# Kernel optimization log

Hardware: AMD Instinct MI355X
Metric: run time of the kernel (lower is better)

The kernel has to match this reference:

```python
"""Hybrid decoder layer stack: parallel head groups (Hymba-style) over a DSA-style sparse attention
branch (lightning indexer + top-k gathered keys, T5 relative bias) and a DeepSeek-V3-style
multi-head latent attention branch (low-rank q/kv, decoupled rotary key). Each branch is
SiLU-gated Mamba-block style; branch outputs are concatenated and sent through one output
projection; DeepNorm post-LayerNorm residual. 16 learned meta tokens are prepended and dropped.

Inputs:  x (BATCH, SEQ, D_MODEL) float32, plus parameters (per-layer ones stacked on a DEPTH axis).
Output:  (BATCH, SEQ, D_MODEL).
"""
import math
import jax, jax.numpy as jnp
from jax import lax
import numpy as np

D_MODEL = 1024
BATCH = 4
SEQ = 4096
DEPTH = 1

N_META = 16
BLOCK_Q = 128
A_HEADS = 8
A_HEAD_DIM = 64
A_WIDTH = A_HEADS * A_HEAD_DIM
IDX_HEADS = 8
IDX_DIM = 64
TOPK_MAX = 256
B_HEADS = 8
B_NOPE = 64
B_ROPE = 32
B_V = 64
B_WIDTH = B_HEADS * B_V
Q_LORA = 256
KV_LORA = 128
ROPE_THETA = 10000.0
REL_BUCKETS = 32
REL_MAX_DIST = 128
D_MIX = A_WIDTH + B_WIDTH
IN_SPLITS = (
    A_WIDTH,
    A_WIDTH,
    A_WIDTH,
    A_WIDTH,
    IDX_HEADS * IDX_DIM,
    IDX_DIM,
    IDX_HEADS,
    Q_LORA,
    KV_LORA,
    B_ROPE,
    B_WIDTH,
)
D_IN = sum(IN_SPLITS)
IN_OFFSETS = tuple(int(v) for v in np.cumsum(IN_SPLITS)[:-1])
ALPHA = (2.0 * DEPTH) ** 0.25
BETA = (8.0 * DEPTH) ** -0.25
LN_EPS = 1e-5
RMS_EPS = 1e-6
NEG = float(np.finfo(np.float32).min)


def layer_norm(x, g, b):
    x32 = x.astype(jnp.float32)
    mu = jnp.mean(x32, axis=-1, keepdims=True)
    var = jnp.mean(jnp.square(x32 - mu), axis=-1, keepdims=True)
    y = (x32 - mu) * lax.rsqrt(var + LN_EPS)
    return (y * g.astype(jnp.float32) + b.astype(jnp.float32)).astype(x.dtype)


def rms_norm(x, g):
    x32 = x.astype(jnp.float32)
    y = x32 * lax.rsqrt(jnp.mean(jnp.square(x32), axis=-1, keepdims=True) + RMS_EPS)
    return (y * g.astype(jnp.float32)).astype(x.dtype)


def apply_rope(x, cos, sin):
    x32 = x.astype(jnp.float32)
    half = x.shape[-1] // 2
    x1, x2 = x32[..., :half], x32[..., half:]
    return jnp.concatenate([x1 * cos - x2 * sin, x2 * cos + x1 * sin], axis=-1).astype(x.dtype)


def t5_bucket(dist):
    max_exact = REL_BUCKETS // 2
    d = jnp.maximum(dist, 0)
    d_f = jnp.maximum(d, 1).astype(jnp.float32)
    large = max_exact + (jnp.log(d_f / max_exact) / math.log(REL_MAX_DIST / max_exact)
                         * (REL_BUCKETS - max_exact)).astype(jnp.int32)
    large = jnp.minimum(large, REL_BUCKETS - 1)
    return jnp.where(d < max_exact, d, large)


def hybrid_layer(h, w_in, w_uq, q_norm_g, w_ukv, kv_norm_g, rel_bias, w_out, ln_g, ln_b,
                 cos, sin, topk, n_blk):
    B, Lp, _ = h.shape
    proj = h @ w_in
    (qa, ka, va, ga, qi, ki, wi, cq, ckv, kpe, gb) = jnp.split(proj, IN_OFFSETS, axis=-1)

    qa = qa.reshape(B, Lp, A_HEADS, A_HEAD_DIM)
    ka = ka.reshape(B, Lp, A_HEADS, A_HEAD_DIM)
    va = va.reshape(B, Lp, A_HEADS, A_HEAD_DIM)
    qi = qi.reshape(B, Lp, IDX_HEADS, IDX_DIM)
    wi = wi * (IDX_HEADS ** -0.5)

    qb = (rms_norm(cq, q_norm_g) @ w_uq).reshape(B, Lp, B_HEADS, B_NOPE + B_ROPE)
    q_nope, q_pe = qb[..., :B_NOPE], qb[..., B_NOPE:]
    q_pe = apply_rope(q_pe, cos[:, None, :], sin[:, None, :])
    kvb = (rms_norm(ckv, kv_norm_g) @ w_ukv).reshape(B, Lp, B_HEADS, B_NOPE + B_V)
    k_nope, vb = kvb[..., :B_NOPE], kvb[..., B_NOPE:]
    k_pe = apply_rope(kpe, cos, sin)

    scale_a = A_HEAD_DIM ** -0.5
    scale_i = IDX_DIM ** -0.5
    scale_b = (B_NOPE + B_ROPE) ** -0.5
    s_pos = jnp.arange(Lp, dtype=jnp.int32)
    bidx = jnp.arange(B)[:, None, None]

    def block(i):
        q0 = i * BLOCK_Q
        t_pos = q0 + jnp.arange(BLOCK_Q, dtype=jnp.int32)
        causal = s_pos[None, :] <= t_pos[:, None]
        sl = lambda a: lax.dynamic_slice_in_dim(a, q0, BLOCK_Q, axis=1)

        rel = jnp.einsum('bqhd,bkd->bqhk', sl(qi), ki,
                         preferred_element_type=jnp.float32) * scale_i
        idx_score = jnp.einsum('bqhk,bqh->bqk', jax.nn.relu(rel),
                               sl(wi).astype(jnp.float32))
        idx_score = jnp.where(s_pos[None, None, :] < N_META, jnp.inf, idx_score)
        idx_score = jnp.where(causal[None], idx_score, -jnp.inf)
        _, sel = lax.top_k(idx_score, topk)
        valid = sel <= t_pos[None, :, None]
        k_sel = ka[bidx, sel]
        v_sel = va[bidx, sel]
        la = jnp.einsum('bqhd,bqkhd->bqhk', sl(qa), k_sel,
                        preferred_element_type=jnp.float32) * scale_a
        bias = rel_bias[t5_bucket(t_pos[None, :, None] - sel)].astype(jnp.float32)
        la = la + jnp.transpose(bias, (0, 1, 3, 2))
        la = jnp.where(valid[:, :, None, :], la, NEG)
        pa = jax.nn.softmax(la, axis=-1).astype(v_sel.dtype)
        oa = jnp.einsum('bqhk,bqkhd->bqhd', pa, v_sel).reshape(B, BLOCK_Q, A_WIDTH)

        lb = (jnp.einsum('bqhd,bkhd->bhqk', sl(q_nope), k_nope, preferred_element_type=jnp.float32)
              + jnp.einsum('bqhr,bkr->bhqk', sl(q_pe), k_pe, preferred_element_type=jnp.float32)) * scale_b
        lb = jnp.where(causal[None, None], lb, NEG)
        pb = jax.nn.softmax(lb, axis=-1).astype(vb.dtype)
        ob = jnp.einsum('bhqk,bkhd->bqhd', pb, vb).reshape(B, BLOCK_Q, B_WIDTH)
        return oa, ob

    oa, ob = lax.map(block, jnp.arange(n_blk, dtype=jnp.int32))
    oa = jnp.transpose(oa, (1, 0, 2, 3)).reshape(B, Lp, A_WIDTH)
    ob = jnp.transpose(ob, (1, 0, 2, 3)).reshape(B, Lp, B_WIDTH)

    mixed = jnp.concatenate([oa * jax.nn.silu(ga), ob * jax.nn.silu(gb)], axis=-1)
    out = mixed @ w_out
    return layer_norm(ALPHA * h + out, ln_g, ln_b)


def setup_inputs(seed: int = 0) -> dict:
    key = jax.random.key(seed)
    ks = jax.random.split(key, 16)
    f32 = jnp.float32
    nrm = lambda k, shape: jax.random.normal(k, shape, dtype=f32)
    return {
        "x": nrm(ks[0], (BATCH, SEQ, D_MODEL)),
        "meta_tokens": nrm(ks[1], (N_META, D_MODEL)),
        "ln_emb_g": 1.0 + 0.02 * nrm(ks[2], (D_MODEL,)),
        "ln_emb_b": 0.02 * nrm(ks[3], (D_MODEL,)),
        "w_in": nrm(ks[4], (DEPTH, D_MODEL, D_IN)) * D_MODEL ** -0.5,
        "w_uq": nrm(ks[5], (DEPTH, Q_LORA, B_HEADS * (B_NOPE + B_ROPE))) * Q_LORA ** -0.5,
        "q_norm_g": 1.0 + 0.02 * nrm(ks[6], (DEPTH, Q_LORA)),
        "w_ukv": nrm(ks[7], (DEPTH, KV_LORA, B_HEADS * (B_NOPE + B_V))) * KV_LORA ** -0.5,
        "kv_norm_g": 1.0 + 0.02 * nrm(ks[8], (DEPTH, KV_LORA)),
        "rel_bias": 0.2 * nrm(ks[9], (REL_BUCKETS, A_HEADS)),
        "w_out": nrm(ks[10], (DEPTH, D_MIX, D_MODEL)) * (D_MIX ** -0.5) * BETA,
        "ln_post_g": 1.0 + 0.02 * nrm(ks[11], (DEPTH, D_MODEL)),
        "ln_post_b": 0.02 * nrm(ks[12], (DEPTH, D_MODEL)),
    }


def reference(x, meta_tokens, ln_emb_g, ln_emb_b, w_in, w_uq, q_norm_g, w_ukv, kv_norm_g,
              rel_bias, w_out, ln_post_g, ln_post_b):
    B, S, D = x.shape
    L = N_META + S
    n_blk = -(-L // BLOCK_Q)
    Lp = n_blk * BLOCK_Q
    topk = min(TOPK_MAX, S // 4)

    meta = jnp.broadcast_to(meta_tokens[None].astype(x.dtype), (B, N_META, D))
    h = jnp.concatenate([meta, x], axis=1)
    h = layer_norm(h, ln_emb_g, ln_emb_b)
    h = jnp.pad(h, ((0, 0), (0, Lp - L), (0, 0)))

    pos = jnp.arange(Lp, dtype=jnp.float32)
    inv_freq = ROPE_THETA ** (-jnp.arange(0, B_ROPE, 2, dtype=jnp.float32) / B_ROPE)
    ang = pos[:, None] * inv_freq[None, :]
    cos, sin = jnp.cos(ang), jnp.sin(ang)

    for l in range(DEPTH):
        h = hybrid_layer(h, w_in[l], w_uq[l], q_norm_g[l], w_ukv[l], kv_norm_g[l], rel_bias,
                         w_out[l], ln_post_g[l], ln_post_b[l], cos, sin, topk, n_blk)
    return h[:, N_META:N_META + S, :]
```

## Files before the change

### kernel.hip

```cpp
#include <hip/hip_runtime.h>
#include <cstdio>
#include <cstdint>
#include <cmath>

constexpr int BATCH = 4, SEQ = 4096, DM = 1024, NMETA = 16;
constexpr int LTOK = NMETA + SEQ;
constexpr int LP = 4160;
constexpr int MROWS = BATCH * LP;
constexpr int MQ = BATCH * SEQ;
constexpr int DIN = 3560, DINP = 3584;
constexpr int OFF_QA = 0, OFF_KA = 512, OFF_VA = 1024, OFF_GA = 1536, OFF_QI = 2048, OFF_KI = 2560, OFF_WI = 2624,
              OFF_CQ = 2632, OFF_CKV = 2888, OFF_KPE = 3016, OFF_GB = 3048;
constexpr int KMLA = 384, NMLA = 1792;
constexpr int TOPK = 256, KSEL = TOPK - NMETA;
constexpr int NW64 = LP / 64;
constexpr float LN_EPS = 1e-5f, RMS_EPS = 1e-6f;
constexpr float ALPHA = 1.189207115002721f;

constexpr size_t MiB = 1u << 20;
constexpr size_t WS_CTL = 0;
constexpr size_t WS_WIN = 2 * MiB;
constexpr size_t WS_WMLA = 9 * MiB;
constexpr size_t WS_WOUT = 11 * MiB;
constexpr size_t WS_KPER = 13 * MiB;
constexpr size_t WS_BM = 15 * MiB;
constexpr size_t WS_CQKVN = 24 * MiB;
constexpr size_t WS_XN = 37 * MiB;
constexpr size_t WS_QKVB = 70 * MiB;
constexpr size_t WS_P = 127 * MiB;
constexpr size_t WS_END = 241 * MiB;

typedef unsigned short bf16;
typedef unsigned long long u64;
typedef unsigned v4u __attribute__((ext_vector_type(4)));
typedef float f32x4 __attribute__((ext_vector_type(4)));

__device__ __forceinline__ float bf2f(bf16 v) { return __uint_as_float((unsigned)v << 16); }
__device__ __forceinline__ unsigned f2bf(float f) { unsigned u = __float_as_uint(f); return (u + 0x7fffu + ((u >> 16) & 1u)) >> 16; }
__device__ __forceinline__ unsigned pk2(float lo, float hi) { return f2bf(lo) | (f2bf(hi) << 16); }
__device__ __forceinline__ float wave_sum(float v) {
#pragma unroll
    for (int o = 1; o < 64; o <<= 1) v += __shfl_xor(v, o);
    return v;
}
__device__ __forceinline__ float wave_max(float v) {
#pragma unroll
    for (int o = 1; o < 64; o <<= 1) v = fmaxf(v, __shfl_xor(v, o));
    return v;
}
__device__ __forceinline__ int wave_isum(int v) {
#pragma unroll
    for (int o = 1; o < 64; o <<= 1) v += __shfl_xor(v, o);
    return v;
}
__device__ __forceinline__ int t5_bucket(int d) {
    if (d < 16) return d < 0 ? 0 : d;
    return 16 + (d >= 19) + (d >= 21) + (d >= 24) + (d >= 27) + (d >= 31) + (d >= 35) + (d >= 40) + (d >= 46) + (d >= 52) + (d >= 59) + (d >= 67) + (d >= 77) + (d >= 87) + (d >= 99) + (d >= 113);
}
__device__ __forceinline__ unsigned fkey(float f) { unsigned u = __float_as_uint(f); return (u & 0x80000000u) ? ~u : (u | 0x80000000u); }

struct Args {
    const float* in[13];
    float* out;
    unsigned char* ws;
    float inv_freq[16];
    int ph_lo, ph_hi;
};

struct Frame {
    int tid, lane, wave, G, bid;
    const float *x, *meta, *lne_g, *lne_b, *w_in, *w_uq, *qn_g, *w_ukv, *kvn_g, *rel_bias, *w_out, *lnp_g, *lnp_b;
    float* out;
    bf16 *Win_t, *Wmla_t, *Wout_t, *KPER, *CQKVN, *XN, *MIX, *QKVB, *P;
    u64* BM;
    float* Z;
};

template <class F> __device__ __forceinline__ void transpose_tile(F src, bf16* dst, int ldk, int n0, int k0, float* scr, int tid) {
    const int ty = tid >> 6, tx = tid & 63;
#pragma unroll
    for (int i = 0; i < 8; ++i) { const int k = ty + 8 * i; scr[k * 65 + tx] = src(k0 + k, n0 + tx); }
    __syncthreads();
    const int nn = tid >> 3, kc = tid & 7;
    v4u o; o.x = pk2(scr[(8 * kc + 0) * 65 + nn], scr[(8 * kc + 1) * 65 + nn]); o.y = pk2(scr[(8 * kc + 2) * 65 + nn], scr[(8 * kc + 3) * 65 + nn]);
    o.z = pk2(scr[(8 * kc + 4) * 65 + nn], scr[(8 * kc + 5) * 65 + nn]); o.w = pk2(scr[(8 * kc + 6) * 65 + nn], scr[(8 * kc + 7) * 65 + nn]);
    *(v4u*)(dst + (size_t)(n0 + nn) * ldk + k0 + 8 * kc) = o;
    __syncthreads();
}
__device__ __forceinline__ void ph_prologue(const Frame& F, float* lds) {
    constexpr int I_IN = (DINP / 64) * (DM / 64), I_MLA = (NMLA / 64) * (KMLA / 64), I_OUT = (DM / 64) * (DM / 64);
    for (int it = F.bid; it < I_IN + I_MLA + I_OUT; it += F.G) {
        if (it < I_IN) {
            const int n0 = (it / (DM / 64)) * 64, k0 = (it % (DM / 64)) * 64; const float* w = F.w_in;
            transpose_tile([=](int k, int n) { return n < DIN ? w[(size_t)k * DIN + n] : 0.f; }, F.Win_t, DM, n0, k0, lds, F.tid);
        } else if (it < I_IN + I_MLA) {
            const int r = it - I_IN, n0 = (r / (KMLA / 64)) * 64, k0 = (r % (KMLA / 64)) * 64;
// ... 26 lines not shown
        const float rstd = 1.f / sqrtf(wave_sum(s2) * (1.f / DM) + LN_EPS);
#pragma unroll
        for (int j = 0; j < 4; ++j) {
            const f32x4 g = ((const f32x4*)F.lne_g)[F.lane + 64 * j], bb = ((const f32x4*)F.lne_b)[F.lane + 64 * j];
            const f32x4 y = v[j] * rstd * g + bb;
            o8[64 * j] = (unsigned long long)pk2(y.x, y.y) | ((unsigned long long)pk2(y.z, y.w) << 32);
        }
    }
}

__device__ __forceinline__ void ph_rms(const Frame& F, const float* inv_freq) {
    const int gw = F.bid * 8 + F.wave, NGW = F.G * 8, lane = F.lane;
    for (int m = gw; m < MROWS; m += NGW) {
        const bf16* pr = F.P + (size_t)m * DINP; const int p = m % LP;
        const unsigned long long cq4 = *(const unsigned long long*)(pr + OFF_CQ + 4 * lane);
        const unsigned ckv2 = *(const unsigned*)(pr + OFF_CKV + 2 * lane);
        float c[4] = {bf2f((bf16)(cq4 & 0xffff)), bf2f((bf16)((cq4 >> 16) & 0xffff)), bf2f((bf16)((cq4 >> 32) & 0xffff)), bf2f((bf16)(cq4 >> 48))};
        float d[2] = {bf2f((bf16)(ckv2 & 0xffff)), bf2f((bf16)(ckv2 >> 16))};
        const float sq = wave_sum(c[0] * c[0] + c[1] * c[1] + c[2] * c[2] + c[3] * c[3]), skv = wave_sum(d[0] * d[0] + d[1] * d[1]);
        const float rq = 1.f / sqrtf(sq * (1.f / 256.f) + RMS_EPS), rkv = 1.f / sqrtf(skv * (1.f / 128.f) + RMS_EPS);
        bf16* o = F.CQKVN + (size_t)m * KMLA;
        *(unsigned long long*)(o + 4 * lane) = (unsigned long long)pk2(c[0] * rq, c[1] * rq) | ((unsigned long long)pk2(c[2] * rq, c[3] * rq) << 32);
        *(unsigned*)(o + 256 + 2 * lane) = pk2(d[0] * rkv, d[1] * rkv);
        if (lane < 16) {
            const float x1 = bf2f(pr[OFF_KPE + lane]), x2 = bf2f(pr[OFF_KPE + 16 + lane]);
            const float ang = (float)p * inv_freq[lane]; const float cs = cosf(ang), sn = sinf(ang);
            F.KPER[(size_t)m * 32 + lane] = (bf16)f2bf(x1 * cs - x2 * sn); F.KPER[(size_t)m * 32 + 16 + lane] = (bf16)f2bf(x2 * cs + x1 * sn);
        }
    }
}

__device__ __forceinline__ void ph_final(const Frame& F) {
    const int gw = F.bid * 8 + F.wave, NGW = F.G * 8, lane = F.lane;
    for (int m = gw; m < MQ; m += NGW) {
        const f32x4* xr = (const f32x4*)(F.x + (size_t)m * DM) + lane; const f32x4* zr = (const f32x4*)(F.Z + (size_t)m * DM) + lane;
        f32x4 v[4]; float s = 0.f;
#pragma unroll
        for (int j = 0; j < 4; ++j) { v[j] = xr[64 * j]; s += (v[j].x + v[j].y) + (v[j].z + v[j].w); }
        const float mean = wave_sum(s) * (1.f / DM); float s2 = 0.f;
#pragma unroll
        for (int j = 0; j < 4; ++j) { v[j] = v[j] - mean; s2 += (v[j].x * v[j].x + v[j].y * v[j].y) + (v[j].z * v[j].z + v[j].w * v[j].w); }
        const float rstd = 1.f / sqrtf(wave_sum(s2) * (1.f / DM) + LN_EPS);
        float t = 0.f;
#pragma unroll
        for (int j = 0; j < 4; ++j) {
            const f32x4 g = ((const f32x4*)F.lne_g)[lane + 64 * j], bb = ((const f32x4*)F.lne_b)[lane + 64 * j];
// ... 201 lines not shown
namespace att {
#define ALAS __attribute__((address_space(3)))
typedef short bf16x8 __attribute__((ext_vector_type(8)));
typedef short s16x4 __attribute__((ext_vector_type(4)));
typedef float f32x16 __attribute__((ext_vector_type(16)));
typedef unsigned u32x4 __attribute__((ext_vector_type(4)));
constexpr int KSLOT = 12288, VSLOT = 8192, KOFF = 0, VOFF = 2 * KSLOT, TABOFF = VOFF + 2 * VSLOT, SCROFF = TABOFF + 512, ATT_LDS = SCROFF + 8 * 128;
constexpr float LOG2E = 1.4426950408889634f;
__device__ __forceinline__ s16x4 vtr(const ALAS unsigned char* p) { return __builtin_bit_cast(s16x4, __builtin_amdgcn_ds_read_tr16_b64_v4i16((ALAS s16x4*)p)); }
__device__ __forceinline__ void glds16(const void* g, ALAS unsigned char* l) { __builtin_amdgcn_global_load_lds((const unsigned*)g, (ALAS unsigned*)l, 16, 0, 0); }
__device__ __forceinline__ int crow(int r, int hi) { return (r & 3) + 8 * (r >> 2) + 4 * hi; }

template <int MIXER> __device__ __forceinline__ void attn_unit(const Frame& F, unsigned char* ldsg, int b, int h, int j, const float* inv_freq) {
    constexpr int DQK = MIXER == 0 ? 64 : 96, ND0 = DQK / 16;
    const int lane = F.lane, w = F.wave, r32 = lane & 31, hi = lane >> 5;
    ALAS unsigned char* lds = (ALAS unsigned char*)ldsg;
    const int NT = 4 * j + 5;
    const int p0q = NMETA + 256 * j + 32 * w, p = p0q + r32, Tmax = (p0q + 31) >> 6;
    const size_t rowb = (size_t)b * LP;
    const bf16* Vb = MIXER == 0 ? F.P + OFF_VA + 64 * h : F.QKVB + 768 + 128 * h + 64;
    const int vpitch = MIXER == 0 ? DINP : NMLA;
    const float cs = (MIXER == 0 ? 0.125f : 0.10206207261596577f) * LOG2E;
    ALAS float* tab = (ALAS float*)(lds + TABOFF); ALAS float* scr = (ALAS float*)(lds + SCROFF + w * 128);
    if (MIXER == 0 && F.tid < 128) tab[F.tid] = F.rel_bias[t5_bucket(F.tid) * 8 + h] * LOG2E;
    const float b31 = MIXER == 0 ? F.rel_bias[31 * 8 + h] * LOG2E : 0.f;
    const bf16* Kg = MIXER == 0 ? F.P + OFF_KA + 64 * h : F.QKVB + 768 + 128 * h;
    const unsigned kpitch = MIXER == 0 ? DINP : NMLA;
    const unsigned koff = (unsigned)(rowb + lane) * kpitch + 8u * w, peoff = (unsigned)(rowb + lane) * 32u + 8u * w;
    const unsigned voff = (unsigned)(rowb + 16 * (w & 3) + (lane >> 2)) * (unsigned)vpitch + (unsigned)((w >> 2) * 32 + (lane & 3) * 8);
#define ISSUE_TILE(T, slot) do { \
        glds16(Kg + (koff + (unsigned)(64 * (T)) * kpitch), lds + KOFF + (slot) * KSLOT + w * 1024); \
        if (MIXER == 1 && w < 4) glds16(F.KPER + (peoff + (unsigned)(64 * (T)) * 32u), lds + KOFF + (slot) * KSLOT + (8 + w) * 1024); \
        glds16(Vb + (voff + (unsigned)(64 * (T)) * (unsigned)vpitch), lds + VOFF + (slot) * VSLOT + w * 1024); } while (0)
    ISSUE_TILE(0, 0);
    bf16x8 qf[ND0];
    { const size_t qrow = rowb + p;
      const bf16* qp = MIXER == 0 ? F.P + qrow * DINP + OFF_QA + 64 * h : F.QKVB + qrow * NMLA + 96 * h;
#pragma unroll
      for (int d0 = 0; d0 < ND0; ++d0) qf[d0] = *(const bf16x8*)(qp + 16 * d0 + 8 * hi);
      if (MIXER == 1) {
        bf16x8 a = qf[4], c = qf[5];
#pragma unroll
        for (int jj = 0; jj < 8; ++jj) { const float x1 = bf2f((bf16)a[jj]), x2 = bf2f((bf16)c[jj]); const float ang = (float)p * inv_freq[8 * hi + jj]; const float co = cosf(ang), sn = sinf(ang);
            a[jj] = (short)f2bf(x1 * co - x2 * sn); c[jj] = (short)f2bf(x2 * co + x1 * sn); }
        qf[4] = a; qf[5] = c; } }
    const u64* bmrow = F.BM + ((size_t)b * SEQ + 256 * j + 32 * w + r32) * NW64;
    u64 mw_next = 0ull; if (MIXER == 0) mw_next = bmrow[0];
    f32x16 o0 = {}, o1 = {};
    float m = -1e30f, l = 0.f;
    for (int T = 0; T < NT; ++T) {
        const int slot = T & 1;
        asm volatile("s_waitcnt vmcnt(0)" ::: "memory");
        __syncthreads();
        const u64 mw = mw_next;
        if (T + 1 < NT) { ISSUE_TILE(T + 1, slot ^ 1); if (MIXER == 0 && T + 1 <= Tmax) mw_next = bmrow[T + 1]; }
        if (T <= Tmax) {
            f32x16 s0 = {}, s1 = {};
            const ALAS unsigned char* kp = lds + KOFF + slot * KSLOT + hi * 1024 + r32 * 16;
#pragma unroll
            for (int d0 = 0; d0 < ND0; ++d0) {
                const bf16x8 k0 = *(const ALAS bf16x8*)(kp + d0 * 2048), k1 = *(const ALAS bf16x8*)(kp + d0 * 2048 + 512);
                s0 = __builtin_amdgcn_mfma_f32_32x32x16_bf16(k0, qf[d0], s0, 0, 0, 0);
                s1 = __builtin_amdgcn_mfma_f32_32x32x16_bf16(k1, qf[d0], s1, 0, 0, 0);
            }
            const int dl = p - 64 * T - 4 * hi;
            const bool nearb = 64 * T + 63 > p0q - (MIXER == 0 ? 113 : 0);
            if (MIXER == 0) {
                const unsigned wl = (unsigned)mw >> (4 * hi), wh = (unsigned)(mw >> 32) >> (4 * hi);
                if (nearb) {
#pragma unroll
                    for (int r = 0; r < 16; ++r) { const int c = (r & 3) + 8 * (r >> 2);
                        const int i0 = min(max(dl - c, 0), 127), i1 = min(max(dl - c - 32, 0), 127);
                        s0[r] = ((wl >> c) & 1u) ? __builtin_fmaf(s0[r], cs, tab[i0]) : -INFINITY;
                        s1[r] = ((wh >> c) & 1u) ? __builtin_fmaf(s1[r], cs, tab[i1]) : -INFINITY; }
                } else {
#pragma unroll
                    for (int r = 0; r < 16; ++r) { const int c = (r & 3) + 8 * (r >> 2);
                        s0[r] = ((wl >> c) & 1u) ? __builtin_fmaf(s0[r], cs, b31) : -INFINITY;
                        s1[r] = ((wh >> c) & 1u) ? __builtin_fmaf(s1[r], cs, b31) : -INFINITY; }
                }
            } else {
                if (nearb) {
#pragma unroll
                    for (int r = 0; r < 16; ++r) { const int c = (r & 3) + 8 * (r >> 2);
                        s0[r] = (c > dl) ? -INFINITY : s0[r] * cs; s1[r] = (c + 32 > dl) ? -INFINITY : s1[r] * cs; }
                } else {
#pragma unroll
                    for (int r = 0; r < 16; ++r) { s0[r] *= cs; s1[r] *= cs; }
                }
            }
            float tmax = fmaxf(s0[0], s1[0]);
#pragma unroll
            for (int r = 1; r < 16; ++r) tmax = fmaxf(tmax, fmaxf(s0[r], s1[r]));
            tmax = fmaxf(tmax, __shfl_xor(tmax, 32));
            if (__any(tmax > m + 8.f)) {
                const float mn = fmaxf(m, tmax), al = __builtin_amdgcn_exp2f(m - mn);
                m = mn; l *= al;
                if (hi == 0) scr[r32] = al;
                asm volatile("s_waitcnt lgkmcnt(0)" ::: "memory");
#pragma unroll
                for (int r = 0; r < 16; ++r) { const float a = scr[crow(r, hi)]; o0[r] *= a; o1[r] *= a; }
            }
            float rs = 0.f;
#pragma unroll
            for (int r = 0; r < 16; ++r) { s0[r] = __builtin_amdgcn_exp2f(s0[r] - m); s1[r] = __builtin_amdgcn_exp2f(s1[r] - m); rs += s0[r] + s1[r]; }
            l += rs;
            bf16x8 pa[4];
#pragma unroll
            for (int ks = 0; ks < 4; ++ks) { u32x4 t;
#pragma unroll
                for (int i = 0; i < 4; ++i) { const float lo = (ks < 2) ? s0[8 * (ks & 1) + 2 * i] : s1[8 * (ks & 1) + 2 * i], hh = (ks < 2) ? s0[8 * (ks & 1) + 2 * i + 1] : s1[8 * (ks & 1) + 2 * i + 1]; t[i] = pg8::cvt_pk_bf16(lo, hh); }
                pa[ks] = __builtin_bit_cast(bf16x8, t); }
            const ALAS unsigned char* vb = lds + VOFF + slot * VSLOT + ((lane >> 4) & 1) * 32 + (lane & 3) * 8 + (4 * hi + ((lane & 15) >> 2)) * 64;
#pragma unroll
            for (int ks = 0; ks < 4; ++ks) {
                const s16x4 a0 = vtr(vb + ks * 1024), a1 = vtr(vb + ks * 1024 + 512), c0 = vtr(vb + 4096 + ks * 1024), c1 = vtr(vb + 4096 + ks * 1024 + 512);
                const bf16x8 v0 = (bf16x8){a0[0], a0[1], a0[2], a0[3], a1[0], a1[1], a1[2], a1[3]}, v1 = (bf16x8){c0[0], c0[1], c0[2], c0[3], c1[0], c1[1], c1[2], c1[3]};
                o0 = __builtin_amdgcn_mfma_f32_32x32x16_bf16(pa[ks], v0, o0, 0, 0, 0);
                o1 = __builtin_amdgcn_mfma_f32_32x32x16_bf16(pa[ks], v1, o1, 0, 0, 0);
            }
        }
    }
#undef ISSUE_TILE
    l += __shfl_xor(l, 32);
    if (hi == 0) scr[r32] = 1.f / l;
    asm volatile("s_waitcnt lgkmcnt(0)" ::: "memory");
    const int gcol = (MIXER == 0 ? OFF_GA : OFF_GB) + 64 * h + r32;
#pragma unroll
    for (int r = 0; r < 16; ++r) {
// ... 4 lines not shown
        bf16* op = F.MIX + ((size_t)b * SEQ + 256 * j + 32 * w + q) * DM + MIXER * 512 + 64 * h + r32;
        op[0] = (bf16)f2bf(y0); op[32] = (bf16)f2bf(y1);
        if ((r & 3) == 3) asm volatile("" ::: "memory");
    }
    asm volatile("s_waitcnt lgkmcnt(0)" ::: "memory");
    __syncthreads();
}
#undef ALAS
}

__device__ __forceinline__ void ph_attn_mfma(const Frame& F, unsigned char* lds, const float* inv_freq) {
    const bool bal = F.G == 256;
    const int nun = bal ? 4 : (1024 - F.bid + F.G - 1) / F.G;
    for (int i = 0; i < nun; ++i) {
        int b, h, j, mixer;
        if (bal) { const int vcu = (F.bid % 8) * 32 + F.bid / 8, bh = vcu >> 3, s = vcu & 7; b = bh >> 3; h = bh & 7; j = i < 2 ? 15 - s : s; mixer = i & 1; }
        else { const int u = F.bid + i * F.G; j = u & 15; h = (u >> 4) & 7; b = (u >> 7) & 3; mixer = u >> 9; }
        if (mixer == 0) att::attn_unit<0>(F, lds, b, h, j, inv_freq); else att::attn_unit<1>(F, lds, b, h, j, inv_freq);
    }
}

namespace idx {
#define ILAS __attribute__((address_space(3)))
typedef short bf16x8 __attribute__((ext_vector_type(8)));
typedef float f32x4 __attribute__((ext_vector_type(4)));
constexpr int NI = 33, NPAIR = 17, CAP = 128;
constexpr int QOFF = 0, CBOFF = 16384  , LCOFF = CBOFF + 256  , NEEDOFF = LCOFF + 64  , RESOFF = NEEDOFF + 64  , LISTOFF = RESOFF + 128  ,
              CHOFF = LISTOFF + 16 * CAP * 8  , IDX_LDS = CHOFF + 512;

__device__ __forceinline__ void index_unit(const Frame& F, unsigned char* ldsg, int b, int u) {
    const int lane = F.lane, w = F.wave, q = lane & 15, g = lane >> 4;
    ILAS unsigned char* lds = (ILAS unsigned char*)ldsg;
    ILAS int* cbuf = (ILAS int*)(lds + CBOFF); ILAS int* lcount = (ILAS int*)(lds + LCOFF); ILAS int* needs = (ILAS int*)(lds + NEEDOFF);
    ILAS unsigned* res = (ILAS unsigned*)(lds + RESOFF); ILAS unsigned* list = (ILAS unsigned*)(lds + LISTOFF);
    const size_t rowb = (size_t)b * LP;
    const int p = NMETA + 16 * u + q;
    const int nkt = u + 2;
    const int ni = (nkt - w + 7) >> 3;
    const int nwrite = 16 * (u >> 4) + 20;
    { const bf16* qp = F.P + (rowb + p) * DINP + OFF_QI + 64 * w + 8 * g;
      *(ILAS bf16x8*)(lds + QOFF + ((w * 2 + 0) * 64 + lane) * 16) = *(const bf16x8*)(qp);
      *(ILAS bf16x8*)(lds + QOFF + ((w * 2 + 1) * 64 + lane) * 16) = *(const bf16x8*)(qp + 32); }
    if (w == 0) { cbuf[lane & 47] = 0; if (lane < 16) lcount[lane] = 0; }
    ILAS float* chs = (ILAS float*)(lds + CHOFF);
    if (w == 1 && lane < 16) { const v4u wv = *(const v4u*)(F.P + (rowb + p) * DINP + OFF_WI);
#pragma unroll
      for (int h = 0; h < 4; ++h) { chs[(2 * h) * 16 + lane] = __uint_as_float(wv[h] << 16) * 0.35355339059327373f * 0.125f; chs[(2 * h + 1) * 16 + lane] = __uint_as_float(wv[h] & 0xffff0000u) * 0.35355339059327373f * 0.125f; } }
    asm volatile("s_waitcnt lgkmcnt(0)" ::: "memory");
    __syncthreads();
    unsigned kr[NI][4];
    const bf16* kptr = F.P + OFF_KI + 8 * g + (unsigned)(rowb + 16 * w + q) * DINP;
    bf16x8 ka0 = {}, ka1 = {}, kb0 = {}, kb1 = {}, na0 = {}, na1 = {}, nb0 = {}, nb1 = {};
    if (ni > 0) { ka0 = *(const bf16x8*)(kptr); ka1 = *(const bf16x8*)(kptr + 32); }
    if (ni > 1) { kb0 = *(const bf16x8*)(kptr + 128 * DINP); kb1 = *(const bf16x8*)(kptr + 128 * DINP + 32); }
#define IDX_KEYS(i_, S0, S1, S2, S3, valid_) do { int g4a = 4 * g; asm volatile("" : "+v"(g4a)); int wo_ = w; asm volatile("" : "+s"(wo_)); const int s0_ = 16 * (wo_ + 8 * (i_)) + g4a; \
        kr[i_][0] = ((valid_) && s0_ + 0 >= NMETA && s0_ + 0 <= p) ? fkey(S0) : 0u; kr[i_][1] = ((valid_) && s0_ + 1 >= NMETA && s0_ + 1 <= p) ? fkey(S1) : 0u; \
        kr[i_][2] = ((valid_) && s0_ + 2 >= NMETA && s0_ + 2 <= p) ? fkey(S2) : 0u; kr[i_][3] = ((valid_) && s0_ + 3 >= NMETA && s0_ + 3 <= p) ? fkey(S3) : 0u; } while (0)
#pragma unroll
    for (int m = 0; m < 16; ++m) {
        const int iA = 2 * m, iB = 2 * m + 1;
        if (iA < ni) {
            kptr += 256 * DINP; asm volatile("" : "+v"(kptr));
            if (iA + 2 < ni) { na0 = *(const bf16x8*)(kptr); na1 = *(const bf16x8*)(kptr + 32); }
            if (iB + 2 < ni) { nb0 = *(const bf16x8*)(kptr + 128 * DINP); nb1 = *(const bf16x8*)(kptr + 128 * DINP + 32); }
            float sa0 = 0.f, sa1 = 0.f, sa2 = 0.f, sa3 = 0.f, sb0 = 0.f, sb1 = 0.f, sb2 = 0.f, sb3 = 0.f;
            unsigned qa = QOFF + lane * 16, qc = CHOFF + q * 4; asm volatile("" : "+v"(qa), "+v"(qc));
#pragma unroll
            for (int h = 0; h < 8; ++h) {
                const bf16x8 q0 = *(const ILAS bf16x8*)(lds + qa + (h * 2 + 0) * 1024), q1 = *(const ILAS bf16x8*)(lds + qa + (h * 2 + 1) * 1024);
                const float chh = *(const ILAS float*)(lds + qc + h * 64);
                f32x4 accA = {0.f, 0.f, 0.f, 0.f}, accB = {0.f, 0.f, 0.f, 0.f};
                accA = __builtin_amdgcn_mfma_f32_16x16x32_bf16(ka0, q0, accA, 0, 0, 0);
                accB = __builtin_amdgcn_mfma_f32_16x16x32_bf16(kb0, q0, accB, 0, 0, 0);
                accA = __builtin_amdgcn_mfma_f32_16x16x32_bf16(ka1, q1, accA, 0, 0, 0);
                accB = __builtin_amdgcn_mfma_f32_16x16x32_bf16(kb1, q1, accB, 0, 0, 0);
                sa0 += fmaxf(accA[0], 0.f) * chh; sa1 += fmaxf(accA[1], 0.f) * chh; sa2 += fmaxf(accA[2], 0.f) * chh; sa3 += fmaxf(accA[3], 0.f) * chh;
                sb0 += fmaxf(accB[0], 0.f) * chh; sb1 += fmaxf(accB[1], 0.f) * chh; sb2 += fmaxf(accB[2], 0.f) * chh; sb3 += fmaxf(accB[3], 0.f) * chh;
                if (h & 1) asm volatile("" ::: "memory");
            }
            IDX_KEYS(iA, sa0, sa1, sa2, sa3, true);
            IDX_KEYS(iB, sb0, sb1, sb2, sb3, iB < ni);
            ka0 = na0; ka1 = na1; kb0 = nb0; kb1 = nb1;
        } else {
            kr[iA][0] = 0u; kr[iA][1] = 0u; kr[iA][2] = 0u; kr[iA][3] = 0u; kr[iB][0] = 0u; kr[iB][1] = 0u; kr[iB][2] = 0u; kr[iB][3] = 0u;
        }
    }
    if (32 < ni) {
        float sa0 = 0.f, sa1 = 0.f, sa2 = 0.f, sa3 = 0.f;
        unsigned qa = QOFF + lane * 16, qc = CHOFF + q * 4; asm volatile("" : "+v"(qa), "+v"(qc));
#pragma unroll
        for (int h = 0; h < 8; ++h) {
            const bf16x8 q0 = *(const ILAS bf16x8*)(lds + qa + (h * 2 + 0) * 1024), q1 = *(const ILAS bf16x8*)(lds + qa + (h * 2 + 1) * 1024);
            const float chh = *(const ILAS float*)(lds + qc + h * 64);
            f32x4 accA = {0.f, 0.f, 0.f, 0.f};
            accA = __builtin_amdgcn_mfma_f32_16x16x32_bf16(ka0, q0, accA, 0, 0, 0);
            accA = __builtin_amdgcn_mfma_f32_16x16x32_bf16(ka1, q1, accA, 0, 0, 0);
            sa0 += fmaxf(accA[0], 0.f) * chh; sa1 += fmaxf(accA[1], 0.f) * chh; sa2 += fmaxf(accA[2], 0.f) * chh; sa3 += fmaxf(accA[3], 0.f) * chh;
        }
        IDX_KEYS(32, sa0, sa1, sa2, sa3, true);
    } else { kr[32][0] = 0u; kr[32][1] = 0u; kr[32][2] = 0u; kr[32][3] = 0u; }
#undef IDX_KEYS
    int rk = 0;
#define IDX_REDUCE(c, out) do { const int nx_ = rk == 2 ? 0 : rk + 1; __hip_atomic_fetch_add(&cbuf[rk * 16 + q], (c), __ATOMIC_RELAXED, __HIP_MEMORY_SCOPE_WORKGROUP); \
        if (w == 0 && lane < 16) cbuf[nx_ * 16 + lane] = 0; \
        asm volatile("s_waitcnt lgkmcnt(0)" ::: "memory"); __syncthreads(); out = cbuf[rk * 16 + q]; rk = nx_; } while (0)
#define IDX_BISECT(X, target, t15, cge, cgt) do { t15 = 0u; cge = 0; \
        for (int bit = 14; bit >= 0; --bit) { const unsigned cand_ = t15 | (1u << bit), C_ = cand_ * 0x00010001u; int c_ = 0; \
            _Pragma("unroll") for (int i = 0; i < NI; ++i) if (i < ni) { c_ = __builtin_popcount((X[i][0] - C_) & 0x80008000u) + c_; c_ = __builtin_popcount((X[i][1] - C_) & 0x80008000u) + c_; } \
            int tot_; IDX_REDUCE(c_, tot_); if (tot_ >= (target)) { t15 = cand_; cge = tot_; } } \
        { const unsigned C_ = (t15 + 1u) * 0x00010001u; int c_ = 0; \
          _Pragma("unroll") for (int i = 0; i < NI; ++i) if (i < ni) { c_ = __builtin_popcount((X[i][0] - C_) & 0x80008000u) + c_; c_ = __builtin_popcount((X[i][1] - C_) & 0x80008000u) + c_; } \
          IDX_REDUCE(c_, cgt); } } while (0)
    unsigned thr = 0u; int sstar = LP;
    unsigned t0; int cge0, cgt0; bool live, big;
    {
        unsigned X[NI][2];
#pragma unroll
        for (int i = 0; i < NI; ++i) { X[i][0] = (((kr[i][1] & 0xffff0000u) | (kr[i][0] >> 16)) >> 1) | 0x80008000u; X[i][1] = (((kr[i][3] & 0xffff0000u) | (kr[i][2] >> 16)) >> 1) | 0x80008000u; }
        IDX_BISECT(X, KSEL, t0, cge0, cgt0);
        live = t0 != 0u;
// ... 56 lines not shown
        }
        if (tie) sstar = lo;
    }
#undef IDX_BISECT
    const unsigned te = thr == 0u ? 1u : thr;
    unsigned short* bm16 = (unsigned short*)(F.BM + ((size_t)b * SEQ + 16 * u + q) * NW64);
#pragma unroll
    for (int i = 0; i < NI; ++i) {
        int wo = w; asm volatile("" : "+s"(wo));
        const int kt = wo + 8 * i;
        if (kt < nwrite) {
            unsigned nib = 0u; int g4c = 4 * g; asm volatile("" : "+v"(g4c));
#pragma unroll
            for (int jj = 0; jj < 4; ++jj) { const unsigned k = kr[i][jj]; const int s = 16 * kt + g4c + jj;
                const bool sel = (s < NMETA) || (k >= te && (k > thr || s <= sstar)); nib |= sel ? (1u << jj) : 0u; }
            unsigned v = nib << (4 * g); v |= __shfl_xor(v, 16); v |= __shfl_xor(v, 32);
            if (g == 0) bm16[kt] = (unsigned short)v;
        }
    }
#undef IDX_REDUCE
    __syncthreads();
}
#undef ILAS
}

__device__ __forceinline__ void ph_index_mfma(const Frame& F, unsigned char* lds) {
    const bool bal = F.G == 256;
    const int nun = bal ? 4 : (1024 - F.bid + F.G - 1) / F.G;
    for (int i = 0; i < nun; ++i) {
        int b, u, bid = F.bid; asm volatile("" : "+s"(bid));
        if (bal) { const int s = bid & 63; b = bid >> 6; u = i == 0 ? 255 - s : i == 1 ? 128 + s : i == 2 ? 127 - s : s; }
        else { const int t = bid + i * F.G; b = t >> 8; u = t & 255; }
        idx::index_unit(F, lds, b, u);
    }
}

#define LAS __attribute__((address_space(3)))
#define XB_TMO      128
#define XB_XCNT(j)  (256  + 64 * (j))
#define XB_XSUB(j)  (1280 + 64 * (j))
#define XB_XGEN(j)  (2304 + 64 * (j))
#define XB_TOP      3328
#define XB_TOPGEN   3392
#define XCD_BAR_WORDS 3456
#define XB_SPIN_CAP (1u << 18)

// ... 47 lines not shown
            __builtin_amdgcn_fence(__ATOMIC_ACQUIRE, "agent");
            xb_add(&bar[XB_XGEN(b.x)], 1u);
            asm volatile("s_waitcnt vmcnt(0)" ::: "memory");
        } else {
            XB_SPIN(xb_ld(&bar[XB_XGEN(b.x)]) == gen, bar);
            __builtin_amdgcn_fence(__ATOMIC_ACQUIRE, "agent");
            asm volatile("s_waitcnt vmcnt(0)" ::: "memory");
        }
    }
    __syncthreads();
}

constexpr int LDS_BYTES = 147456, MISC_OFF = 131072 + 320;
__global__ void __launch_bounds__(512, 2) fwd(Args args) {
    extern __shared__ __attribute__((aligned(16))) unsigned char lds[];
    Frame F;
    F.tid = threadIdx.x; F.lane = F.tid & 63; F.wave = __builtin_amdgcn_readfirstlane(F.tid >> 6); F.G = gridDim.x; F.bid = blockIdx.x;
    F.x = args.in[0]; F.meta = args.in[1]; F.lne_g = args.in[2]; F.lne_b = args.in[3]; F.w_in = args.in[4]; F.w_uq = args.in[5]; F.qn_g = args.in[6];
    F.w_ukv = args.in[7]; F.kvn_g = args.in[8]; F.rel_bias = args.in[9]; F.w_out = args.in[10]; F.lnp_g = args.in[11]; F.lnp_b = args.in[12];
    F.out = args.out;
    unsigned char* ws = args.ws;
    F.Win_t = (bf16*)(ws + WS_WIN); F.Wmla_t = (bf16*)(ws + WS_WMLA); F.Wout_t = (bf16*)(ws + WS_WOUT); F.KPER = (bf16*)(ws + WS_KPER);
    F.BM = (u64*)(ws + WS_BM); F.CQKVN = (bf16*)(ws + WS_CQKVN); F.XN = (bf16*)(ws + WS_XN); F.MIX = (bf16*)(ws + WS_XN);
    F.QKVB = (bf16*)(ws + WS_QKVB); F.P = (bf16*)(ws + WS_P); F.Z = (float*)(ws + WS_P);
    const int lo = args.ph_lo, hi = args.ph_hi;
    volatile LAS unsigned* MISC = (volatile LAS unsigned*)((LAS unsigned char*)lds + MISC_OFF);
    if (F.tid < 32) MISC[F.tid] = 0u;
    __syncthreads();
    XcdBarrier bar = xcd_barrier_post((unsigned*)(ws + WS_CTL) + 4096, MISC + 8);
#define IN(k) (lo <= (k) && (k) < hi)
#define SEAM(k) do { if (IN(k) && IN((k) + 1)) xcd_barrier(bar); } while (0)
    if (IN(0)) ph_prologue(F, (float*)lds);
    SEAM(0);
    PG8_LAS unsigned char* ring = (PG8_LAS unsigned char*)lds;
    if (IN(1)) { pg8::Gemm g{F.XN, F.Win_t, MROWS, DINP, DM}; pg8::StaticOrder S; S.init(MROWS, DINP, F.G, F.bid); pg8::EpiBf16 E{F.P, DINP};
        pg8::gemm_phase<pg8::EpiBf16, pg8::StaticOrder, true, true>(ring, g, S, E); }
    SEAM(1);
    if (IN(2)) ph_rms(F, args.inv_freq);
    SEAM(2);
    if (IN(3)) { { pg8::Gemm g{F.CQKVN, F.Wmla_t, MROWS, NMLA, KMLA}; pg8::StaticOrder S; S.init(MROWS, NMLA, F.G, F.bid); pg8::EpiBf16 E{F.QKVB, NMLA};
        pg8::gemm_phase<pg8::EpiBf16, pg8::StaticOrder, true, true>(ring, g, S, E); }
        __syncthreads(); ph_index_mfma(F, lds); }
    SEAM(3);
    if (IN(4)) ph_attn_mfma(F, lds, args.inv_freq);
    SEAM(4);
    if (IN(5)) { pg8::Gemm g{F.MIX, F.Wout_t, MQ, DM, DM}; pg8::StaticOrder S; S.init(MQ, DM, F.G, F.bid); pg8::EpiF32 E{F.Z, DM, nullptr};
        pg8::gemm_phase<pg8::EpiF32, pg8::StaticOrder, true, true>(ring, g, S, E); }
// ... 31 lines not shown
```

Before: 840.0 us.

## Compact indexer keys, prescale queries, and restructure attention softmax around fixed bias offset

During the RMS phase the indexer key slice is copied into a compact 64-wide buffer, so the indexer reads contiguous rows instead of rows strided across the wide projection output. In attention, the softmax scale is folded into the Q fragments and the constant far-distance bias is used as the initial MFMA accumulator, with the table stored relative to it. Masking becomes bitwise selects, and the running max starts at zero and is only rescaled when a tile exceeds the threshold. The indexer inner loop is left un-unrolled and uses med3 for ReLU. The risks are extra rounding from prescaling Q in bf16 and a changed max-tracking scheme that could overflow if the threshold logic is wrong.

```diff
diff --git a/kernel.hip b/kernel.hip
--- a/kernel.hip
+++ b/kernel.hip
@@ -28,7 +28,8 @@
 constexpr size_t WS_XN = 37 * MiB;
 constexpr size_t WS_QKVB = 70 * MiB;
 constexpr size_t WS_P = 127 * MiB;
-constexpr size_t WS_END = 241 * MiB;
+constexpr size_t WS_KIC = 241 * MiB;
+constexpr size_t WS_END = 244 * MiB;
 
 typedef unsigned short bf16;
 typedef unsigned long long u64;
@@ -71,7 +72,7 @@
     int tid, lane, wave, G, bid;
     const float *x, *meta, *lne_g, *lne_b, *w_in, *w_uq, *qn_g, *w_ukv, *kvn_g, *rel_bias, *w_out, *lnp_g, *lnp_b;
     float* out;
-    bf16 *Win_t, *Wmla_t, *Wout_t, *KPER, *CQKVN, *XN, *MIX, *QKVB, *P;
+    bf16 *Win_t, *Wmla_t, *Wout_t, *KPER, *CQKVN, *XN, *MIX, *QKVB, *P, *KIC;
     u64* BM;
     float* Z;
 };
@@ -144,6 +145,7 @@
         bf16* o = F.CQKVN + (size_t)m * KMLA;
         *(unsigned long long*)(o + 4 * lane) = (unsigned long long)pk2(c[0] * rq, c[1] * rq) | ((unsigned long long)pk2(c[2] * rq, c[3] * rq) << 32);
         *(unsigned*)(o + 256 + 2 * lane) = pk2(d[0] * rkv, d[1] * rkv);
+        if (lane >= 32 && lane < 40) *(v4u*)(F.KIC + (size_t)m * 64 + 8 * (lane - 32)) = *(const v4u*)(pr + OFF_KI + 8 * (lane - 32));
         if (lane < 16) {
             const float x1 = bf2f(pr[OFF_KPE + lane]), x2 = bf2f(pr[OFF_KPE + 16 + lane]);
             const float ang = (float)p * inv_freq[lane]; const float cs = cosf(ang), sn = sinf(ang);
@@ -391,8 +393,8 @@
     const int vpitch = MIXER == 0 ? DINP : NMLA;
     const float cs = (MIXER == 0 ? 0.125f : 0.10206207261596577f) * LOG2E;
     ALAS float* tab = (ALAS float*)(lds + TABOFF); ALAS float* scr = (ALAS float*)(lds + SCROFF + w * 128);
-    if (MIXER == 0 && F.tid < 128) tab[F.tid] = F.rel_bias[t5_bucket(F.tid) * 8 + h] * LOG2E;
     const float b31 = MIXER == 0 ? F.rel_bias[31 * 8 + h] * LOG2E : 0.f;
+    if (MIXER == 0 && F.tid < 128) tab[F.tid] = F.rel_bias[t5_bucket(F.tid) * 8 + h] * LOG2E - b31;
     const bf16* Kg = MIXER == 0 ? F.P + OFF_KA + 64 * h : F.QKVB + 768 + 128 * h;
     const unsigned kpitch = MIXER == 0 ? DINP : NMLA;
     const unsigned koff = (unsigned)(rowb + lane) * kpitch + 8u * w, peoff = (unsigned)(rowb + lane) * 32u + 8u * w;
@@ -411,12 +413,20 @@
         bf16x8 a = qf[4], c = qf[5];
 #pragma unroll
         for (int jj = 0; jj < 8; ++jj) { const float x1 = bf2f((bf16)a[jj]), x2 = bf2f((bf16)c[jj]); const float ang = (float)p * inv_freq[8 * hi + jj]; const float co = cosf(ang), sn = sinf(ang);
-            a[jj] = (short)f2bf(x1 * co - x2 * sn); c[jj] = (short)f2bf(x2 * co + x1 * sn); }
-        qf[4] = a; qf[5] = c; } }
+            a[jj] = (short)f2bf((x1 * co - x2 * sn) * cs); c[jj] = (short)f2bf((x2 * co + x1 * sn) * cs); }
+        qf[4] = a; qf[5] = c; }
+#pragma unroll
+      for (int d0 = 0; d0 < (MIXER == 1 ? 4 : ND0); ++d0) { bf16x8 a = qf[d0];
+#pragma unroll
+        for (int jj = 0; jj < 8; ++jj) a[jj] = (short)f2bf(bf2f((bf16)a[jj]) * cs);
+        qf[d0] = a; } }
     const u64* bmrow = F.BM + ((size_t)b * SEQ + 256 * j + 32 * w + r32) * NW64;
     u64 mw_next = 0ull; if (MIXER == 0) mw_next = bmrow[0];
     f32x16 o0 = {}, o1 = {};
-    float m = -1e30f, l = 0.f;
+    float m = 0.f, l = 0.f;
+    f32x16 negm;
+#pragma unroll
+    for (int r = 0; r < 16; ++r) negm[r] = b31;
     for (int T = 0; T < NT; ++T) {
         const int slot = T & 1;
         asm volatile("s_waitcnt vmcnt(0)" ::: "memory");
@@ -424,7 +434,7 @@
         const u64 mw = mw_next;
         if (T + 1 < NT) { ISSUE_TILE(T + 1, slot ^ 1); if (MIXER == 0 && T + 1 <= Tmax) mw_next = bmrow[T + 1]; }
         if (T <= Tmax) {
-            f32x16 s0 = {}, s1 = {};
+            f32x16 s0 = negm, s1 = negm;
             const ALAS unsigned char* kp = lds + KOFF + slot * KSLOT + hi * 1024 + r32 * 16;
 #pragma unroll
             for (int d0 = 0; d0 < ND0; ++d0) {
@@ -440,40 +450,40 @@
 #pragma unroll
                     for (int r = 0; r < 16; ++r) { const int c = (r & 3) + 8 * (r >> 2);
                         const int i0 = min(max(dl - c, 0), 127), i1 = min(max(dl - c - 32, 0), 127);
-                        s0[r] = ((wl >> c) & 1u) ? __builtin_fmaf(s0[r], cs, tab[i0]) : -INFINITY;
-                        s1[r] = ((wh >> c) & 1u) ? __builtin_fmaf(s1[r], cs, tab[i1]) : -INFINITY; }
-                } else {
-#pragma unroll
-                    for (int r = 0; r < 16; ++r) { const int c = (r & 3) + 8 * (r >> 2);
-                        s0[r] = ((wl >> c) & 1u) ? __builtin_fmaf(s0[r], cs, b31) : -INFINITY;
-                        s1[r] = ((wh >> c) & 1u) ? __builtin_fmaf(s1[r], cs, b31) : -INFINITY; }
+                        s0[r] += tab[i0]; s1[r] += tab[i1]; }
                 }
-            } else {
-                if (nearb) {
-#pragma unroll
-                    for (int r = 0; r < 16; ++r) { const int c = (r & 3) + 8 * (r >> 2);
-                        s0[r] = (c > dl) ? -INFINITY : s0[r] * cs; s1[r] = (c + 32 > dl) ? -INFINITY : s1[r] * cs; }
-                } else {
-#pragma unroll
-                    for (int r = 0; r < 16; ++r) { s0[r] *= cs; s1[r] *= cs; }
+#pragma unroll
+                for (int r = 0; r < 16; ++r) { const int c = (r & 3) + 8 * (r >> 2);
+                    const unsigned k0 = (unsigned)__builtin_amdgcn_sbfe(wl, c, 1), k1 = (unsigned)__builtin_amdgcn_sbfe(wh, c, 1);
+                    s0[r] = __uint_as_float((__float_as_uint(s0[r]) & k0) | (0xff800000u & ~k0));
+                    s1[r] = __uint_as_float((__float_as_uint(s1[r]) & k1) | (0xff800000u & ~k1)); }
+            } else if (nearb) {
+#pragma unroll
+                for (int r = 0; r < 16; ++r) { const int c = (r & 3) + 8 * (r >> 2);
+                    s0[r] = (c > dl) ? -INFINITY : s0[r]; s1[r] = (c + 32 > dl) ? -INFINITY : s1[r]; }
+            }
+            float ta = __builtin_fmaxf(__builtin_fmaxf(s0[0], s0[1]), s1[0]), tb = __builtin_fmaxf(__builtin_fmaxf(s0[2], s0[3]), s1[1]);
+            ta = __builtin_fmaxf(__builtin_fmaxf(ta, s1[2]), s1[3]);
+#pragma unroll
+            for (int r = 4; r < 16; r += 4) { ta = __builtin_fmaxf(__builtin_fmaxf(ta, s0[r]), s0[r + 1]); tb = __builtin_fmaxf(__builtin_fmaxf(tb, s0[r + 2]), s0[r + 3]);
+                ta = __builtin_fmaxf(__builtin_fmaxf(ta, s1[r]), s1[r + 1]); tb = __builtin_fmaxf(__builtin_fmaxf(tb, s1[r + 2]), s1[r + 3]); }
+            float tmax = __builtin_fmaxf(ta, tb);
+            { auto rr = __builtin_amdgcn_permlane32_swap(__float_as_uint(tmax), __float_as_uint(tmax), false, false); tmax = __builtin_fmaxf(__uint_as_float(rr[0]), __uint_as_float(rr[1])); }
+            if (T == 0 || __any(tmax > 8.f)) {
+                const float dm = T == 0 ? tmax : __builtin_fmaxf(tmax, 0.f), al = __builtin_amdgcn_exp2f(-dm);
+                m += dm; l *= al;
+#pragma unroll
+                for (int r = 0; r < 16; ++r) { s0[r] -= dm; s1[r] -= dm; negm[r] -= dm; }
+                if (T != 0) {
+                    if (hi == 0) scr[r32] = al;
+                    asm volatile("s_waitcnt lgkmcnt(0)" ::: "memory");
+#pragma unroll
+                    for (int r = 0; r < 16; ++r) { const float a = scr[crow(r, hi)]; o0[r] *= a; o1[r] *= a; }
                 }
             }
-            float tmax = fmaxf(s0[0], s1[0]);
-#pragma unroll
-            for (int r = 1; r < 16; ++r) tmax = fmaxf(tmax, fmaxf(s0[r], s1[r]));
-            tmax = fmaxf(tmax, __shfl_xor(tmax, 32));
-            if (__any(tmax > m + 8.f)) {
-                const float mn = fmaxf(m, tmax), al = __builtin_amdgcn_exp2f(m - mn);
-                m = mn; l *= al;
-                if (hi == 0) scr[r32] = al;
-                asm volatile("s_waitcnt lgkmcnt(0)" ::: "memory");
-#pragma unroll
-                for (int r = 0; r < 16; ++r) { const float a = scr[crow(r, hi)]; o0[r] *= a; o1[r] *= a; }
-            }
-            float rs = 0.f;
-#pragma unroll
-            for (int r = 0; r < 16; ++r) { s0[r] = __builtin_amdgcn_exp2f(s0[r] - m); s1[r] = __builtin_amdgcn_exp2f(s1[r] - m); rs += s0[r] + s1[r]; }
-            l += rs;
+#pragma unroll
+            for (int r = 0; r < 16; ++r) { s0[r] = __builtin_amdgcn_exp2f(s0[r]); s1[r] = __builtin_amdgcn_exp2f(s1[r]); }
+            { f32x16 sm = s0 + s1; l += ((sm[0] + sm[1]) + (sm[2] + sm[3])) + ((sm[4] + sm[5]) + (sm[6] + sm[7])) + (((sm[8] + sm[9]) + (sm[10] + sm[11])) + ((sm[12] + sm[13]) + (sm[14] + sm[15]))); }
             bf16x8 pa[4];
 #pragma unroll
             for (int ks = 0; ks < 4; ++ks) { u32x4 t;
@@ -524,6 +534,8 @@
 
 namespace idx {
 #define ILAS __attribute__((address_space(3)))
+#define IGAS __attribute__((address_space(1)))
+__device__ __forceinline__ float relu1(float x) { return __builtin_amdgcn_fmed3f(x, 0.f, __builtin_inff()); }
 typedef short bf16x8 __attribute__((ext_vector_type(8)));
 typedef float f32x4 __attribute__((ext_vector_type(4)));
 constexpr int NI = 33, NPAIR = 17, CAP = 128;
@@ -551,10 +563,10 @@
     asm volatile("s_waitcnt lgkmcnt(0)" ::: "memory");
     __syncthreads();
     unsigned kr[NI][4];
-    const bf16* kptr = F.P + OFF_KI + 8 * g + (unsigned)(rowb + 16 * w + q) * DINP;
+    const bf16* kptr = F.KIC + 8 * g + (unsigned)(rowb + 16 * w + q) * 64u;
     bf16x8 ka0 = {}, ka1 = {}, kb0 = {}, kb1 = {}, na0 = {}, na1 = {}, nb0 = {}, nb1 = {};
-    if (ni > 0) { ka0 = *(const bf16x8*)(kptr); ka1 = *(const bf16x8*)(kptr + 32); }
-    if (ni > 1) { kb0 = *(const bf16x8*)(kptr + 128 * DINP); kb1 = *(const bf16x8*)(kptr + 128 * DINP + 32); }
+    if (ni > 0) { ka0 = *(const IGAS bf16x8*)(kptr); ka1 = *(const IGAS bf16x8*)(kptr + 32); }
+    if (ni > 1) { kb0 = *(const IGAS bf16x8*)(kptr + 128 * 64); kb1 = *(const IGAS bf16x8*)(kptr + 128 * 64 + 32); }
 #define IDX_KEYS(i_, S0, S1, S2, S3, valid_) do { int g4a = 4 * g; asm volatile("" : "+v"(g4a)); int wo_ = w; asm volatile("" : "+s"(wo_)); const int s0_ = 16 * (wo_ + 8 * (i_)) + g4a; \
         kr[i_][0] = ((valid_) && s0_ + 0 >= NMETA && s0_ + 0 <= p) ? fkey(S0) : 0u; kr[i_][1] = ((valid_) && s0_ + 1 >= NMETA && s0_ + 1 <= p) ? fkey(S1) : 0u; \
         kr[i_][2] = ((valid_) && s0_ + 2 >= NMETA && s0_ + 2 <= p) ? fkey(S2) : 0u; kr[i_][3] = ((valid_) && s0_ + 3 >= NMETA && s0_ + 3 <= p) ? fkey(S3) : 0u; } while (0)
@@ -562,23 +574,22 @@
     for (int m = 0; m < 16; ++m) {
         const int iA = 2 * m, iB = 2 * m + 1;
         if (iA < ni) {
-            kptr += 256 * DINP; asm volatile("" : "+v"(kptr));
-            if (iA + 2 < ni) { na0 = *(const bf16x8*)(kptr); na1 = *(const bf16x8*)(kptr + 32); }
-            if (iB + 2 < ni) { nb0 = *(const bf16x8*)(kptr + 128 * DINP); nb1 = *(const bf16x8*)(kptr + 128 * DINP + 32); }
+            kptr += 256 * 64; asm volatile("" : "+v"(kptr));
+            if (iA + 2 < ni) { na0 = *(const IGAS bf16x8*)(kptr); na1 = *(const IGAS bf16x8*)(kptr + 32); }
+            if (iB + 2 < ni) { nb0 = *(const IGAS bf16x8*)(kptr + 128 * 64); nb1 = *(const IGAS bf16x8*)(kptr + 128 * 64 + 32); }
             float sa0 = 0.f, sa1 = 0.f, sa2 = 0.f, sa3 = 0.f, sb0 = 0.f, sb1 = 0.f, sb2 = 0.f, sb3 = 0.f;
-            unsigned qa = QOFF + lane * 16, qc = CHOFF + q * 4; asm volatile("" : "+v"(qa), "+v"(qc));
-#pragma unroll
-            for (int h = 0; h < 8; ++h) {
-                const bf16x8 q0 = *(const ILAS bf16x8*)(lds + qa + (h * 2 + 0) * 1024), q1 = *(const ILAS bf16x8*)(lds + qa + (h * 2 + 1) * 1024);
-                const float chh = *(const ILAS float*)(lds + qc + h * 64);
+            unsigned qa = QOFF + lane * 16, qc = CHOFF + q * 4;
+#pragma nounroll
+            for (int h = 0; h < 8; ++h, qa += 2048, qc += 64) {
+                const bf16x8 q0 = *(const ILAS bf16x8*)(lds + qa), q1 = *(const ILAS bf16x8*)(lds + qa + 1024);
+                const float chh = *(const ILAS float*)(lds + qc);
                 f32x4 accA = {0.f, 0.f, 0.f, 0.f}, accB = {0.f, 0.f, 0.f, 0.f};
                 accA = __builtin_amdgcn_mfma_f32_16x16x32_bf16(ka0, q0, accA, 0, 0, 0);
                 accB = __builtin_amdgcn_mfma_f32_16x16x32_bf16(kb0, q0, accB, 0, 0, 0);
                 accA = __builtin_amdgcn_mfma_f32_16x16x32_bf16(ka1, q1, accA, 0, 0, 0);
                 accB = __builtin_amdgcn_mfma_f32_16x16x32_bf16(kb1, q1, accB, 0, 0, 0);
-                sa0 += fmaxf(accA[0], 0.f) * chh; sa1 += fmaxf(accA[1], 0.f) * chh; sa2 += fmaxf(accA[2], 0.f) * chh; sa3 += fmaxf(accA[3], 0.f) * chh;
-                sb0 += fmaxf(accB[0], 0.f) * chh; sb1 += fmaxf(accB[1], 0.f) * chh; sb2 += fmaxf(accB[2], 0.f) * chh; sb3 += fmaxf(accB[3], 0.f) * chh;
-                if (h & 1) asm volatile("" ::: "memory");
+                sa0 += relu1(accA[0]) * chh; sa1 += relu1(accA[1]) * chh; sa2 += relu1(accA[2]) * chh; sa3 += relu1(accA[3]) * chh;
+                sb0 += relu1(accB[0]) * chh; sb1 += relu1(accB[1]) * chh; sb2 += relu1(accB[2]) * chh; sb3 += relu1(accB[3]) * chh;
             }
             IDX_KEYS(iA, sa0, sa1, sa2, sa3, true);
             IDX_KEYS(iB, sb0, sb1, sb2, sb3, iB < ni);
@@ -597,7 +608,7 @@
             f32x4 accA = {0.f, 0.f, 0.f, 0.f};
             accA = __builtin_amdgcn_mfma_f32_16x16x32_bf16(ka0, q0, accA, 0, 0, 0);
             accA = __builtin_amdgcn_mfma_f32_16x16x32_bf16(ka1, q1, accA, 0, 0, 0);
-            sa0 += fmaxf(accA[0], 0.f) * chh; sa1 += fmaxf(accA[1], 0.f) * chh; sa2 += fmaxf(accA[2], 0.f) * chh; sa3 += fmaxf(accA[3], 0.f) * chh;
+            sa0 += relu1(accA[0]) * chh; sa1 += relu1(accA[1]) * chh; sa2 += relu1(accA[2]) * chh; sa3 += relu1(accA[3]) * chh;
         }
         IDX_KEYS(32, sa0, sa1, sa2, sa3, true);
     } else { kr[32][0] = 0u; kr[32][1] = 0u; kr[32][2] = 0u; kr[32][3] = 0u; }
@@ -700,6 +711,7 @@
     __syncthreads();
 }
 #undef ILAS
+#undef IGAS
 }
 
 __device__ __forceinline__ void ph_index_mfma(const Frame& F, unsigned char* lds) {
@@ -793,7 +805,7 @@
     unsigned char* ws = args.ws;
     F.Win_t = (bf16*)(ws + WS_WIN); F.Wmla_t = (bf16*)(ws + WS_WMLA); F.Wout_t = (bf16*)(ws + WS_WOUT); F.KPER = (bf16*)(ws + WS_KPER);
     F.BM = (u64*)(ws + WS_BM); F.CQKVN = (bf16*)(ws + WS_CQKVN); F.XN = (bf16*)(ws + WS_XN); F.MIX = (bf16*)(ws + WS_XN);
-    F.QKVB = (bf16*)(ws + WS_QKVB); F.P = (bf16*)(ws + WS_P); F.Z = (float*)(ws + WS_P);
+    F.QKVB = (bf16*)(ws + WS_QKVB); F.P = (bf16*)(ws + WS_P); F.Z = (float*)(ws + WS_P); F.KIC = (bf16*)(ws + WS_KIC);
     const int lo = args.ph_lo, hi = args.ph_hi;
     volatile LAS unsigned* MISC = (volatile LAS unsigned*)((LAS unsigned char*)lds + MISC_OFF);
     if (F.tid < 32) MISC[F.tid] = 0u;
```

Result: faster. 794.0 us (-5.5%).
